# Kernel optimization log

Measured on AMD Instinct MI355X. Metric: run time of the kernel, lower is better.

## Reference

```python
"""Hybrid decoder trunk: 4 layers (YOCO-style dual path).

Layers 0..N_A-1 (mixer A): gated multi-scale retention (chunkwise recurrent) + gated memory cross-attention.
After the last A layer a single shared K/V (GQA, partial rotary) is projected from the residual stream.
Layers N_A..DEPTH-1 (mixer B): gated sliding-window GQA with learned attention sinks over the shared K/V
+ gated memory cross-attention. Sandwich RMSNorm around every layer's single mixer sub-layer.

Inputs: x (BATCH, SEQ, D_MODEL) f32, mem (BATCH, 256, D_MODEL) f32, positions (BATCH, SEQ) int32, weights.
Output: (BATCH, SEQ, D_MODEL).
"""
import jax, jax.numpy as jnp
from jax import lax
import numpy as np

D_MODEL = 2048
BATCH = 4
SEQ = 4096
DEPTH = 4

N_A = DEPTH // 2
N_B = DEPTH - N_A
RET_DIM = 256
RET_HEADS = D_MODEL // RET_DIM
RET_WIDTH = RET_HEADS * RET_DIM
RET_CHUNK = 128
RET_THETA = 10000.0
SWA_DIM = 64
SWA_HEADS = D_MODEL // SWA_DIM
SWA_KV_HEADS = SWA_HEADS // 8
SWA_WIDTH = SWA_HEADS * SWA_DIM
SWA_KV_WIDTH = SWA_KV_HEADS * SWA_DIM
WINDOW = 128
ROPE_THETA = 500000.0
ROT_DIM = SWA_DIM // 4
MEM_TOKENS = 256
MEM_HEADS = 4
MEM_DIM = D_MODEL // 8
MEM_WIDTH = MEM_HEADS * MEM_DIM
IN_A = 4 * RET_WIDTH + 2 * MEM_WIDTH
IN_B = 2 * SWA_WIDTH + 2 * MEM_WIDTH
MIX_WIDTH = RET_WIDTH + MEM_WIDTH
EPS = 1e-6


def rms_norm(x, g):
    xf = x.astype(jnp.float32)
    y = xf * lax.rsqrt(jnp.mean(xf * xf, axis=-1, keepdims=True) + EPS)
    return (y * g.astype(jnp.float32)).astype(x.dtype)


def head_rms(x):
    xf = x.astype(jnp.float32)
    return xf * lax.rsqrt(jnp.mean(xf * xf, axis=-1, keepdims=True) + EPS)


def rope(x, positions, rot_dim, theta):
    inv = theta ** (-jnp.arange(0, rot_dim, 2, dtype=jnp.float32) / rot_dim)
    ang = positions.astype(jnp.float32)[..., None] * inv
    cos = jnp.cos(ang)[:, :, None, :].astype(x.dtype)
    sin = jnp.sin(ang)[:, :, None, :].astype(x.dtype)
    half = rot_dim // 2
    x1, x2, rest = x[..., :half], x[..., half:rot_dim], x[..., rot_dim:]
    return jnp.concatenate([x1 * cos - x2 * sin, x2 * cos + x1 * sin, rest], axis=-1)


def retention_chunkwise(q, k, v):
    """Multi-scale retention, chunkwise recurrent form. q,k,v (B, S, H, d) -> (B, S, H, d) f32."""
    B, S, H, dk = q.shape
    dv = v.shape[-1]
    C = RET_CHUNK
    N = S // C
    f32 = jnp.float32
    log_gamma = jnp.log(1.0 - jnp.exp2(-5.0 - jnp.arange(H, dtype=f32)))

    def to_chunks(t):
        return t.astype(f32).reshape(B, N, C, H, t.shape[-1]).transpose(1, 0, 3, 2, 4)

    qc, kc, vc = to_chunks(q), to_chunks(k), to_chunks(v)
    idx = jnp.arange(C, dtype=f32)
    diff = idx[:, None] - idx[None, :]
    decay = jnp.where(diff[None] >= 0,
                      jnp.exp(log_gamma[:, None, None] * jnp.maximum(diff, 0.0)[None]), 0.0)
    xi = jnp.exp(log_gamma[:, None] * (idx + 1.0))[:, :, None]
    zeta = jnp.exp(log_gamma[:, None] * (C - 1.0 - idx))[:, :, None]
    g_chunk = jnp.exp(log_gamma * C)[:, None, None]

    def step(R, inp):
        q_, k_, v_ = inp
        inner = jnp.einsum('bhnd,bhmd->bhnm', q_, k_) * decay
        o = (jnp.einsum('bhnm,bhmv->bhnv', inner, v_)
             + jnp.einsum('bhnd,bhdv->bhnv', q_ * xi, R))
        R = R * g_chunk + jnp.einsum('bhmd,bhmv->bhdv', k_ * zeta, v_)
        return R, o

    R0 = jnp.zeros((B, H, dk, dv), f32)
    _, o = lax.scan(step, R0, (qc, kc, vc))
    return o.transpose(1, 0, 3, 2, 4).reshape(B, S, H, dv)


def swa_sinks(q, k, v, sinks):
    """Causal sliding-window GQA with per-head sink logits, banded 128-blocks.
    q (B,S,Hq,d), k,v (B,S,Hkv,d), sinks (Hq,) -> (B,S,Hq*d)."""
    B, S, Hq, d = q.shape
    Hkv = k.shape[2]
    G = Hq // Hkv
    W = WINDOW
    N = S // W
    qb = q.reshape(B, N, W, Hkv, G, d)
    kb = k.reshape(B, N, W, Hkv, d)
    vb = v.reshape(B, N, W, Hkv, d)
    zeros = jnp.zeros_like(kb[:, :1])
    kk = jnp.concatenate([jnp.concatenate([zeros, kb[:, :-1]], axis=1), kb], axis=2)
    vv = jnp.concatenate([jnp.concatenate([zeros, vb[:, :-1]], axis=1), vb], axis=2)
    s = jnp.einsum('bnqkgd,bnjkd->bnkgqj', qb, kk).astype(jnp.float32) * (d ** -0.5)
    qi = jnp.arange(W)[:, None] + W
    kj = jnp.arange(2 * W)[None, :]
    rel = qi - kj
    band = (rel >= 0) & (rel < W)
    not_pad = (jnp.arange(N)[:, None, None] > 0) | (kj[None] >= W)
    mask = band[None] & not_pad
    s = jnp.where(mask[None, :, None, None], s, -1e30)
    sink = sinks.astype(jnp.float32).reshape(1, 1, Hkv, G, 1, 1)
    m = jnp.maximum(jnp.max(s, axis=-1, keepdims=True), sink)
    p = jnp.exp(s - m)
    denom = jnp.sum(p, axis=-1, keepdims=True) + jnp.exp(sink - m)
    p = (p / denom).astype(v.dtype)
    o = jnp.einsum('bnkgqj,bnjkd->bnqkgd', p, vv)
    return o.reshape(B, S, Hq * d)


def mem_attention(qm, mk, mv):
    s = jnp.einsum('bshd,bmhd->bhsm', qm, mk).astype(jnp.float32) * (qm.shape[-1] ** -0.5)
    p = jax.nn.softmax(s, axis=-1).astype(mv.dtype)
    o = jnp.einsum('bhsm,bmhd->bshd', p, mv)
    return o.reshape(qm.shape[0], qm.shape[1], -1)


def setup_inputs(seed: int = 0) -> dict:
    key = jax.random.key(seed)
    ks = jax.random.split(key, 14)
    f32 = jnp.float32

    def w(k, shape, fan_in):
        return jax.random.normal(k, shape, f32) * (fan_in ** -0.5)

    x = jax.random.normal(ks[0], (BATCH, SEQ, D_MODEL), f32)
    mem = jax.random.normal(ks[1], (BATCH, MEM_TOKENS, D_MODEL), f32)
    positions = (jax.random.randint(ks[2], (BATCH, 1), 0, 1024, dtype=jnp.int32)
                 + jnp.arange(SEQ, dtype=jnp.int32)[None, :])
    pre_norm_g = 1.0 + 0.05 * jax.random.normal(ks[3], (DEPTH, D_MODEL), f32)
    post_norm_g = 1.0 + 0.05 * jax.random.normal(ks[4], (DEPTH, D_MODEL), f32)
    mem_norm_g = 1.0 + 0.05 * jax.random.normal(ks[5], (DEPTH, D_MODEL), f32)
    kv_norm_g = 1.0 + 0.05 * jax.random.normal(ks[6], (D_MODEL,), f32)
    w_in_a = w(ks[7], (N_A, D_MODEL, IN_A), D_MODEL)
    w_in_b = w(ks[8], (N_B, D_MODEL, IN_B), D_MODEL)
    w_kv_b = w(ks[9], (D_MODEL, 2 * SWA_KV_WIDTH), D_MODEL)
    sinks_b = 0.5 * jax.random.normal(ks[10], (N_B, SWA_HEADS), f32)
    w_mem_kv = w(ks[11], (DEPTH, D_MODEL, 2 * MEM_WIDTH), D_MODEL)
    w_out = w(ks[12], (DEPTH, MIX_WIDTH, D_MODEL), MIX_WIDTH)
    return {"x": x, "mem": mem, "positions": positions,
            "pre_norm_g": pre_norm_g, "post_norm_g": post_norm_g,
            "mem_norm_g": mem_norm_g, "kv_norm_g": kv_norm_g,
            "w_in_a": w_in_a, "w_in_b": w_in_b, "w_kv_b": w_kv_b,
            "sinks_b": sinks_b, "w_mem_kv": w_mem_kv, "w_out": w_out}


def reference(x, mem, positions, pre_norm_g, post_norm_g, mem_norm_g, kv_norm_g,
              w_in_a, w_in_b, w_kv_b, sinks_b, w_mem_kv, w_out):
    B, S, _ = x.shape
    M = mem.shape[1]
    h = x
    k_shared = None
    v_shared = None
    for l in range(DEPTH):
        y = rms_norm(h, pre_norm_g[l])
        mkv = rms_norm(mem, mem_norm_g[l]) @ w_mem_kv[l]
        mk = mkv[..., :MEM_WIDTH].reshape(B, M, MEM_HEADS, MEM_DIM)
        mv = mkv[..., MEM_WIDTH:].reshape(B, M, MEM_HEADS, MEM_DIM)
        if l < N_A:
            z = y @ w_in_a[l]
            q, k, v, g, qm, gm = jnp.split(
                z, np.cumsum([RET_WIDTH] * 4 + [MEM_WIDTH]).tolist(), axis=-1)
            q = rope(q.reshape(B, S, RET_HEADS, RET_DIM), positions, RET_DIM, RET_THETA)
            k = rope(k.reshape(B, S, RET_HEADS, RET_DIM), positions, RET_DIM, RET_THETA) * (RET_DIM ** -0.5)
            v = v.reshape(B, S, RET_HEADS, RET_DIM)
            o_main = head_rms(retention_chunkwise(q, k, v)).astype(x.dtype).reshape(B, S, RET_WIDTH)
        else:
            z = y @ w_in_b[l - N_A]
            q, g, qm, gm = jnp.split(
                z, np.cumsum([SWA_WIDTH, SWA_WIDTH, MEM_WIDTH]).tolist(), axis=-1)
            q = rope(q.reshape(B, S, SWA_HEADS, SWA_DIM), positions, ROT_DIM, ROPE_THETA)
            o_main = swa_sinks(q, k_shared, v_shared, sinks_b[l - N_A])
        o_main = o_main * jax.nn.silu(g)
        o_mem = mem_attention(qm.reshape(B, S, MEM_HEADS, MEM_DIM), mk, mv) * jax.nn.silu(gm)
        out = jnp.concatenate([o_main, o_mem], axis=-1) @ w_out[l]
        h = h + rms_norm(out, post_norm_g[l])
        if l == N_A - 1:
            kv = rms_norm(h, kv_norm_g) @ w_kv_b
            k_shared = rope(kv[..., :SWA_KV_WIDTH].reshape(B, S, SWA_KV_HEADS, SWA_DIM),
                            positions, ROT_DIM, ROPE_THETA)
            v_shared = kv[..., SWA_KV_WIDTH:].reshape(B, S, SWA_KV_HEADS, SWA_DIM)
    return h
```

## Files before the change

### kernel.hip

```cpp
#include <hip/hip_runtime.h>
#include <hip/hip_cooperative_groups.h>
#include <cstdio>
#include <cstdint>
#include <cmath>
namespace cg = cooperative_groups;

#ifndef MK_SINGLE
#define MK_SINGLE 1
#endif

#ifndef EN_MASK
#define EN_MASK 0xFFFF
#endif
#define EN(b) ((EN_MASK >> (b)) & 1)
#define LAS __attribute__((address_space(3)))
typedef unsigned short bf16_t;
typedef short bf16x8 __attribute__((ext_vector_type(8)));
typedef float f32x4 __attribute__((ext_vector_type(4)));
typedef float f32x2 __attribute__((ext_vector_type(2)));
typedef unsigned u32x4 __attribute__((ext_vector_type(4)));
typedef unsigned u32x2 __attribute__((ext_vector_type(2)));

constexpr int T = 16384, D = 2048, SEQ = 4096;
constexpr float EPS = 1e-6f;
// ... 320 lines not shown
#pragma unroll
    for (int k = 0; k < 4; ++k) r[k] = cvt_pk_bf16(bflo(o[k]) * silu(bflo(g[k])), bfhi(o[k]) * silu(bfhi(g[k])));
    return r;
}

__device__ __forceinline__ void sincos_f(float ang, float& c, float& s) {
    const double a = (double)ang, k = rint(a * 0.63661977236758134308);
    double r = fma(-k, 1.57079632679489661923, a); r = fma(-k, 6.123233995736766e-17, r);
    const double r2 = r * r;
    const double sn = r * (1.0 + r2 * (-1.0 / 6 + r2 * (1.0 / 120 + r2 * (-1.0 / 5040 + r2 * (1.0 / 362880 + r2 * (-1.0 / 39916800))))));
    const double cs = 1.0 + r2 * (-0.5 + r2 * (1.0 / 24 + r2 * (-1.0 / 720 + r2 * (1.0 / 40320 + r2 * (-1.0 / 3628800 + r2 * (1.0 / 479001600))))));
    const int q = ((int)k) & 3;
    const float fs = (float)sn, fc = (float)cs;
    c = (q == 0) ? fc : (q == 1) ? -fs : (q == 2) ? -fc : fs;
    s = (q == 0) ? fs : (q == 1) ? fc : (q == 2) ? -fs : -fc;
}

__device__ __forceinline__ void convert_block(const float* W, int ldw, int col0, int ncols, int K, const float* gain, bf16_t* WT, LAS float* scr, int gw, int NGW, int lane) {
    const int nblk = ncols / 32, items = (K / 64) * nblk;
    for (int it = gw; it < items; it += NGW) {
        const int kb = it / nblk, nb = it % nblk, k0 = 64 * kb, n0 = 32 * nb;
        const int c = lane & 7;
        f32x4 g0 = (f32x4){1.f, 1.f, 1.f, 1.f}, g1 = g0;
        if (gain) { g0 = *(const f32x4*)(gain + k0 + 8 * c); g1 = *(const f32x4*)(gain + k0 + 8 * c + 4); }
        const float* wp = W + (size_t)(k0 + (lane >> 5)) * ldw + col0 + n0 + (lane & 31);
        float v[32];
#pragma unroll
        for (int i = 0; i < 32; ++i) v[i] = wp[(size_t)(2 * i) * ldw];
#pragma unroll
        for (int i = 0; i < 32; ++i) scr[(2 * i + (lane >> 5)) * 33 + (lane & 31)] = v[i];
        LDS_WAIT();
#pragma unroll
        for (int j = 0; j < 4; ++j) { const int n = (lane >> 3) + 8 * j; const LAS float* s = scr + (8 * c) * 33 + n;
            u32x4 o; o.x = cvt_pk_bf16(s[0 * 33] * g0[0], s[1 * 33] * g0[1]); o.y = cvt_pk_bf16(s[2 * 33] * g0[2], s[3 * 33] * g0[3]);
            o.z = cvt_pk_bf16(s[4 * 33] * g1[0], s[5 * 33] * g1[1]); o.w = cvt_pk_bf16(s[6 * 33] * g1[2], s[7 * 33] * g1[3]);
            *(u32x4*)(WT + (size_t)(n0 + n) * K + k0 + 8 * c) = o; }
        LDS_WAIT();
    }
}

__device__ __forceinline__ void convert_layer(const Params& p, int l, LAS float* scr, int gw, int NGW, int lane) {
    int wz_ = 0; asm volatile("" : "+s"(wz_)); unsigned char* ws = p.ws + wz_;
    bf16_t* WNAT = (bf16_t*)(ws + WS_WNAT); bf16_t* WSWP = (bf16_t*)(ws + WS_WSWP); bf16_t* WOUT = (bf16_t*)(ws + WS_WOUT);
    const float* pg = p.pre_g + (size_t)l * D;
    if (l < 2) {
        const float* W = p.w_in_a + (size_t)l * D * 10240;
        convert_block(W, 10240, 2048, 2048, D, pg, WNAT, scr, gw, NGW, lane);
        convert_block(W, 10240, 6144, 2048, D, pg, WNAT + (size_t)2048 * D, scr, gw, NGW, lane);
        convert_block(W, 10240, 0, 2048, D, pg, WNAT + (size_t)4096 * D, scr, gw, NGW, lane);
        convert_block(W, 10240, 8192, 2048, D, pg, WNAT + (size_t)6144 * D, scr, gw, NGW, lane);
        convert_block(W, 10240, 4096, 2048, D, pg, WSWP + (size_t)2048 * D, scr, gw, NGW, lane);
    } else {
        const float* W = p.w_in_b + (size_t)(l - 2) * D * 6144;
        convert_block(W, 6144, 2048, 2048, D, pg, WNAT, scr, gw, NGW, lane);
        convert_block(W, 6144, 0, 2048, D, pg, WNAT + (size_t)2048 * D, scr, gw, NGW, lane);
        convert_block(W, 6144, 4096, 2048, D, pg, WNAT + (size_t)4096 * D, scr, gw, NGW, lane);
        if (l == 2) {
            convert_block(p.w_kv_b, 512, 0, 256, D, p.kv_g, WNAT + (size_t)6144 * D, scr, gw, NGW, lane);
            convert_block(p.w_kv_b, 512, 256, 256, D, p.kv_g, WSWP, scr, gw, NGW, lane);
        }
    }
    convert_block(p.w_out + (size_t)l * 3072 * D, D, 0, D, 3072, nullptr, WOUT, scr, gw, NGW, lane);
}

__device__ __forceinline__ void norm_row_bf16(const float* xrow, bf16_t* orow, int lane) {
    const f32x4* xr = (const f32x4*)xrow + lane;
    f32x4 v[8]; float s = 0.f;
#pragma unroll
    for (int j = 0; j < 8; ++j) { v[j] = xr[64 * j]; s += (v[j][0] * v[j][0] + v[j][1] * v[j][1]) + (v[j][2] * v[j][2] + v[j][3] * v[j][3]); }
    const float rs = rsqrtf(wave_sum(s, lane) * (1.f / D) + EPS);
    u32x2* o8 = (u32x2*)orow + lane;
#pragma unroll
    for (int j = 0; j < 8; ++j) { u32x2 w; w.x = cvt_pk_bf16(v[j][0] * rs, v[j][1] * rs); w.y = cvt_pk_bf16(v[j][2] * rs, v[j][3] * rs); o8[64 * j] = w; }
}

__device__ __forceinline__ void norm_row2_bf16(const float* xrow, bf16_t* orow, size_t stride, int lane) {
    f32x4 v[2][8]; float s[2] = {0.f, 0.f};
#pragma unroll
    for (int r = 0; r < 2; ++r) { const f32x4* xr = (const f32x4*)(xrow + r * stride) + lane;
#pragma unroll
        for (int j = 0; j < 8; ++j) v[r][j] = xr[64 * j]; }
#pragma unroll
    for (int r = 0; r < 2; ++r) {
#pragma unroll
        for (int j = 0; j < 8; ++j) s[r] += (v[r][j][0] * v[r][j][0] + v[r][j][1] * v[r][j][1]) + (v[r][j][2] * v[r][j][2] + v[r][j][3] * v[r][j][3]);
        const float rs = rsqrtf(wave_sum(s[r], lane) * (1.f / D) + EPS);
        u32x2* o8 = (u32x2*)(orow + r * stride) + lane;
#pragma unroll
        for (int j = 0; j < 8; ++j) { u32x2 w; w.x = cvt_pk_bf16(v[r][j][0] * rs, v[r][j][1] * rs); w.y = cvt_pk_bf16(v[r][j][2] * rs, v[r][j][3] * rs); o8[64 * j] = w; }
    }
}
__device__ __forceinline__ void phase_p0(const Params& p, LAS unsigned char* lds, int tid, int wave, int lane) {
    asm volatile("" : "+v"(lane), "+v"(tid));
    int wz_ = 0; asm volatile("" : "+s"(wz_)); unsigned char* ws = p.ws + wz_;
    const int G = gridDim.x, gw = blockIdx.x * NWAVES + wave, NGW = G * NWAVES;
    const size_t gt = (size_t)blockIdx.x * NTHREADS + tid, NT = (size_t)G * NTHREADS;
    f32x2* tabN = (f32x2*)(ws + WS_TABN); f32x2* swat = (f32x2*)(ws + WS_SWAT);
    for (size_t i = gt; i < (size_t)T * 128; i += NT) { const int tok = (int)(i >> 7), j = (int)(i & 127); float c, s; sincos_f((float)p.pos[tok] * p.inv_ret[j], c, s); tabN[i] = (f32x2){c, s}; }
    for (size_t i = gt; i < (size_t)T * 8; i += NT) { const int tok = (int)(i >> 3), j = (int)(i & 7); float c, s; sincos_f((float)p.pos[tok] * p.inv_swa[j], c, s); swat[i] = (f32x2){c, s}; }
    for (int m = gw; m < 1024; m += NGW) norm_row_bf16(p.mem + (size_t)m * D, (bf16_t*)(ws + WS_MEMN) + (size_t)m * D, lane);
    for (int m = gw; m < T; m += 2 * NGW) norm_row2_bf16(p.x + (size_t)m * D, (bf16_t*)(ws + WS_YN) + (size_t)m * D, (size_t)NGW * D, lane);
    LAS float* scr = (LAS float*)(lds + wave * 16384);
    for (int l = 0; l < 4; ++l) {
        convert_block(p.w_mem_kv + (size_t)l * D * 2048, 2048, 0, 1024, D, p.mem_g + (size_t)l * D, (bf16_t*)(ws + WS_WMK) + (size_t)l * 1024 * D, scr, gw, NGW, lane);
        convert_block(p.w_mem_kv + (size_t)l * D * 2048, 2048, 1024, 1024, D, p.mem_g + (size_t)l * D, (bf16_t*)(ws + WS_WMV) + (size_t)l * 1024 * D, scr, gw, NGW, lane);
    }
    convert_layer(p, 0, scr, gw, NGW, lane);
}

__device__ __forceinline__ void phase_norm(const Params& p, int l, LAS unsigned char* lds, int wave, int lane) {
    asm volatile("" : "+v"(lane));
    int wz_ = 0; asm volatile("" : "+s"(wz_)); unsigned char* ws = p.ws + wz_;
    const int gw = blockIdx.x * NWAVES + wave, NGW = gridDim.x * NWAVES;
    const bf16_t* OUTH = (const bf16_t*)(ws + WS_OUTF); bf16_t* YN = (bf16_t*)(ws + WS_YN);
    const float* hin = ((l == 0) ? p.x : p.out) + wz_; float* hout = p.out + wz_;
    f32x4 pg[8];
#pragma unroll
    for (int j = 0; j < 8; ++j) pg[j] = *((const f32x4*)(p.post_g + wz_ + (size_t)l * D) + lane + 64 * j);
    for (int m0 = gw; m0 < T; m0 += 2 * NGW) {
        f32x4 o[2][8], h[2][8];
#pragma unroll
        for (int r = 0; r < 2; ++r) { const int m = m0 + r * NGW;
            const u32x2* orow = (const u32x2*)(OUTH + (size_t)m * D) + lane; const f32x4* hrow = (const f32x4*)(hin + (size_t)m * D) + lane;
#pragma unroll
            for (int j = 0; j < 8; ++j) { const u32x2 ow = orow[64 * j]; o[r][j] = (f32x4){bflo(ow.x), bfhi(ow.x), bflo(ow.y), bfhi(ow.y)}; h[r][j] = hrow[64 * j]; } }
#pragma unroll
        for (int r = 0; r < 2; ++r) { const int m = m0 + r * NGW;
            float s = 0.f;
#pragma unroll
            for (int j = 0; j < 8; ++j) s += (o[r][j][0] * o[r][j][0] + o[r][j][1] * o[r][j][1]) + (o[r][j][2] * o[r][j][2] + o[r][j][3] * o[r][j][3]);
            const float rs = rsqrtf(wave_sum(s, lane) * (1.f / D) + EPS);
            float s2 = 0.f;
#pragma unroll
            for (int j = 0; j < 8; ++j) { h[r][j] = h[r][j] + o[r][j] * rs * pg[j]; s2 += (h[r][j][0] * h[r][j][0] + h[r][j][1] * h[r][j][1]) + (h[r][j][2] * h[r][j][2] + h[r][j][3] * h[r][j][3]); }
            f32x4* drow = (f32x4*)(hout + (size_t)m * D) + lane;
#pragma unroll
            for (int j = 0; j < 8; ++j) drow[64 * j] = h[r][j];
            if (l < 3) {
                const float rs2 = rsqrtf(wave_sum(s2, lane) * (1.f / D) + EPS);
                u32x2* o8 = (u32x2*)(YN + (size_t)m * D) + lane;
#pragma unroll
                for (int j = 0; j < 8; ++j) { u32x2 w; w.x = cvt_pk_bf16(h[r][j][0] * rs2, h[r][j][1] * rs2); w.y = cvt_pk_bf16(h[r][j][2] * rs2, h[r][j][3] * rs2); o8[64 * j] = w; }
            }
        }
    }
    if (l < 3) convert_layer(p, l + 1, (LAS float*)(lds + wave * 16384), gw, NGW, lane);
}

typedef short v4i16_t __attribute__((ext_vector_type(4)));
__device__ __forceinline__ unsigned mulh2(unsigned a, pg8::f16x2_t z) { const pg8::f16x2_t r = __builtin_bit_cast(pg8::f16x2_t, a) * z; return __builtin_bit_cast(unsigned, r); }
__device__ __forceinline__ v4i16_t lds_tr(const LAS unsigned char* p) { return __builtin_amdgcn_ds_read_tr16_b64_v4i16((LAS v4i16_t*)p); }
__device__ __forceinline__ void scan_unit(const bf16_t* Zk, const bf16_t* KVT, bf16_t* RT, LAS unsigned char* lds, int u, int wave, int lane) {
    asm volatile("" : "+v"(lane));
    const int b = u >> 6, h = (u >> 3) & 7, sl = u & 7, fr = lane & 15, fq = lane >> 4;
    const int dk0 = wave * 32, dv0 = sl * 32;
    const float lg = logf(1.f - exp2f(-5.f - (float)h));
    const float gch = expf(lg * 128.f);
    constexpr int KP = 80;
    const int krow = lane >> 2, kcc = lane & 3;
    const bf16_t* kbase = Zk + (size_t)(b * SEQ + krow) * 8192 + h * 256 + dk0 + kcc * 8;
    const bf16_t* vbase = KVT + (size_t)(2048 + h * 256 + dv0 + fr) * T + b * SEQ + fq * 8;
    bf16_t* rbase = RT + (size_t)((b * 8 + h) * 32) * 65536 + (size_t)(dv0 + fr) * 256 + dk0 + 4 * fq;
    LAS unsigned char* kl = lds + wave * (128 * KP);
    const int kst = krow * KP + kcc * 16;
    const int ktr = (8 * fq + (fr >> 2)) * KP + (fr & 3) * 8;
    pg8::f16x2_t zz[8];
#pragma unroll
    for (int k = 0; k < 8; ++k) { const _Float16 z = (_Float16)expf(lg * (float)(127 - (krow + 16 * k))); zz[k] = (pg8::f16x2_t){z, z}; }
    f32x4 acc[2][2];
#pragma unroll
    for (int a = 0; a < 2; ++a)
#pragma unroll
        for (int c = 0; c < 2; ++c) acc[a][c] = (f32x4){0.f, 0.f, 0.f, 0.f};
    u32x4 k0[8], k1[8]; bf16x8 b0[2][4], b1[2][4];
#define SC_LOAD(K_, B_, n_) do { _Pragma("unroll") for (int k_ = 0; k_ < 8; ++k_) K_[k_] = *(const u32x4*)(kbase + (size_t)((n_) * 128 + 16 * k_) * 8192); \
        _Pragma("unroll") for (int t_ = 0; t_ < 2; ++t_) _Pragma("unroll") for (int k_ = 0; k_ < 4; ++k_) B_[t_][k_] = ldg8(vbase + (size_t)(t_ * 16) * T + (n_) * 128 + k_ * 32); } while (0)
#define SC_STORE(n_) do { _Pragma("unroll") for (int mt_ = 0; mt_ < 2; ++mt_) _Pragma("unroll") for (int nt_ = 0; nt_ < 2; ++nt_) { u32x2 w_; \
        w_.x = cvt_pk_bf16(acc[mt_][nt_][0], acc[mt_][nt_][1]); w_.y = cvt_pk_bf16(acc[mt_][nt_][2], acc[mt_][nt_][3]); \
        *(u32x2*)(rbase + (size_t)(n_) * 65536 + nt_ * 16 * 256 + mt_ * 16) = w_; } } while (0)
#define SC_COMP(K_, B_) do { \
        _Pragma("unroll") for (int k_ = 0; k_ < 8; ++k_) { const u32x4 s_ = K_[k_]; u32x4 t_; t_.x = mulh2(s_.x, zz[k_]); t_.y = mulh2(s_.y, zz[k_]); t_.z = mulh2(s_.z, zz[k_]); t_.w = mulh2(s_.w, zz[k_]); \
            *(LAS u32x4*)(kl + kst + k_ * 16 * KP) = t_; } \
        LDS_WAIT(); \
        bf16x8 A_[2][4]; \
        _Pragma("unroll") for (int mt_ = 0; mt_ < 2; ++mt_) _Pragma("unroll") for (int k_ = 0; k_ < 4; ++k_) { \
            const v4i16_t lo_ = lds_tr(kl + ktr + (k_ * 32) * KP + mt_ * 32), hi_ = lds_tr(kl + ktr + (k_ * 32 + 4) * KP + mt_ * 32); \
            A_[mt_][k_] = (bf16x8){lo_.x, lo_.y, lo_.z, lo_.w, hi_.x, hi_.y, hi_.z, hi_.w}; } \
        LDS_WAIT(); \
        _Pragma("unroll") for (int mt_ = 0; mt_ < 2; ++mt_) _Pragma("unroll") for (int nt_ = 0; nt_ < 2; ++nt_) { acc[mt_][nt_] = acc[mt_][nt_] * gch; \
        _Pragma("unroll") for (int k_ = 0; k_ < 4; ++k_) acc[mt_][nt_] = mfma16(A_[mt_][k_], B_[nt_][k_], acc[mt_][nt_]); } } while (0)
    SC_LOAD(k0, b0, 0);
    for (int n = 0; n < 32; n += 2) {
        SC_STORE(n);
        if (n < 30) SC_LOAD(k1, b1, n + 1);
        SC_COMP(k0, b0);
        SC_STORE(n + 1);
        if (n < 30) { SC_LOAD(k0, b0, n + 2); SC_COMP(k1, b1); }
    }
#undef SC_LOAD
#undef SC_STORE
#undef SC_COMP
}

__device__ __forceinline__ void retc_unit(const Params& p, int u, LAS unsigned char* lds, int tid, int wave, int lane) {
    asm volatile("" : "+v"(lane), "+v"(tid));
    int wz_ = 0; asm volatile("" : "+s"(wz_)); unsigned char* ws = p.ws + wz_;
    bf16_t* Z = (bf16_t*)(ws + WS_Z); const bf16_t* KVT = (const bf16_t*)(ws + WS_KVT); const bf16_t* RT = (const bf16_t*)(ws + WS_RT);
    const int b = u >> 8, h = (u >> 5) & 7, n = u & 31, fr = lane & 15, fq = lane >> 4;
    const int tok0 = b * SEQ + n * 128, q0 = wave * 16;
    const float lg = logf(1.f - exp2f(-5.f - (float)h));
    LAS unsigned char* X = lds; LAS unsigned char* Y = lds + REG_B;
    bf16x8 qf[8];
#pragma unroll
    for (int ks = 0; ks < 8; ++ks) qf[ks] = ldg8(Z + (size_t)(tok0 + q0 + fr) * 8192 + 4096 + h * 256 + ks * 32 + fq * 8);
    const unsigned char* rt = (const unsigned char*)(RT + (size_t)((b * 8 + h) * 32 + n) * 65536);
    __syncthreads();
    stage_tile<128, 512, 544>(X, rt, 512, tid);
    stage_tile<128, 512, 544>(Y, rt + 128 * 512, 512, tid);
    __syncthreads();
    f32x4 acc[16];
#pragma unroll
    for (int nt = 0; nt < 16; ++nt) acc[nt] = (f32x4){0.f, 0.f, 0.f, 0.f};
#pragma unroll
    for (int nt = 0; nt < 16; ++nt) {
        const LAS unsigned char* rp = (nt < 8 ? X : Y) + ((nt & 7) * 16 + fr) * 544 + fq * 16;
#pragma unroll
        for (int ks = 0; ks < 8; ++ks) acc[nt] = mfma16(qf[ks], lds8(rp + ks * 64), acc[nt]);
    }
    {
        f32x4 xi;
#pragma unroll
        for (int i = 0; i < 4; ++i) xi[i] = expf(lg * (float)(q0 + 4 * fq + i + 1));
#pragma unroll
        for (int nt = 0; nt < 16; ++nt) acc[nt] = acc[nt] * xi;
    }
    __syncthreads();
    stage_tile<128, 512, 544>(X, (const unsigned char*)(Z + (size_t)tok0 * 8192 + h * 256), 8192 * 2, tid);
    stage_tile<256, 256, 288>(Y, (const unsigned char*)(KVT + (size_t)(2048 + h * 256) * T + tok0), (size_t)T * 2, tid);
    __syncthreads();
    f32x4 s[8];
#pragma unroll
    for (int nt = 0; nt < 8; ++nt) {
        s[nt] = (f32x4){0.f, 0.f, 0.f, 0.f};
        const LAS unsigned char* kp = X + (nt * 16 + fr) * 544 + fq * 16;
#pragma unroll
        for (int ks = 0; ks < 8; ++ks) s[nt] = mfma16(lds8(kp + ks * 64), qf[ks], s[nt]);
    }
    __syncthreads();
    LAS unsigned char* Pw = X + wave * 9216;
    {
        const float lg2 = lg * 1.4426950408889634f; const int qpos = q0 + fr;
#pragma unroll
        for (int nt = 0; nt < 8; ++nt) {
            f32x4 v;
#pragma unroll
            for (int i = 0; i < 4; ++i) { const int d = qpos - (nt * 16 + 4 * fq + i); v[i] = d >= 0 ? s[nt][i] * exp2f(lg2 * (float)d) : 0.f; }
            u32x2 w; w.x = cvt_pk_bf16(v[0], v[1]); w.y = cvt_pk_bf16(v[2], v[3]);
            *(LAS u32x2*)(Pw + fr * 288 + (nt * 16 + 4 * fq) * 2) = w;
        }
    }
    LDS_WAIT();
#pragma unroll
    for (int ks = 0; ks < 4; ++ks) {
        const bf16x8 pf = lds8(Pw + fr * 288 + ks * 64 + fq * 16);
#pragma unroll
        for (int nt = 0; nt < 16; ++nt) acc[nt] = mfma16(pf, lds8(Y + (nt * 16 + fr) * 288 + ks * 64 + fq * 16), acc[nt]);
    }
    u32x4 gvr[8];
#pragma unroll
    for (int k = 0; k < 8; ++k) { const int c = lane + 64 * k, row = c >> 5, cc = c & 31;
        gvr[k] = *(const u32x4*)(Z + (size_t)(tok0 + q0 + row) * 8192 + h * 256 + cc * 8 + 2048); }
    f32x4 ss = (f32x4){0.f, 0.f, 0.f, 0.f};
#pragma unroll
    for (int nt = 0; nt < 16; ++nt) ss = ss + acc[nt] * acc[nt];
#pragma unroll
    for (int o = 1; o < 16; o <<= 1)
#pragma unroll
        for (int i = 0; i < 4; ++i) ss[i] += shx(ss[i], o, lane);
    f32x4 rs;
#pragma unroll
    for (int i = 0; i < 4; ++i) rs[i] = rsqrtf(ss[i] * (1.f / 256.f) + EPS);
    LDS_WAIT();
#pragma unroll
    for (int nt = 0; nt < 16; ++nt)
#pragma unroll
        for (int i = 0; i < 4; ++i) *(LAS unsigned short*)(Pw + (4 * fq + i) * 544 + (nt * 16 + fr) * 2) = f2bf(acc[nt][i] * rs[i]);
    LDS_WAIT();
#pragma unroll
    for (int k = 0; k < 8; ++k) {
        const int c = lane + 64 * k, row = c >> 5, cc = c & 31;
        const u32x4 ov = *(const LAS u32x4*)(Pw + row * 544 + cc * 16);
        const size_t ro = (size_t)(tok0 + q0 + row) * 8192 + h * 256 + cc * 8;
        *(u32x4*)(Z + ro + 4096) = gate8(ov, gvr[k]);
    }
}

__device__ __forceinline__ void memattn_unit(const Params& p, int l, int u, int zld, int qcol0, LAS unsigned char* lds, int tid, int wave, int lane) {
    asm volatile("" : "+v"(lane), "+v"(tid));
    int wz_ = 0; asm volatile("" : "+s"(wz_)); unsigned char* ws = p.ws + wz_;
    bf16_t* Z = (bf16_t*)(ws + WS_Z); const bf16_t* MK = (const bf16_t*)(ws + WS_MK); const bf16_t* MVT = (const bf16_t*)(ws + WS_MVT);
    const int b = u >> 7, hm = (u >> 5) & 3, qb = u & 31, fr = lane & 15, fq = lane >> 4;
    const int tok0 = b * SEQ + qb * 128, q0 = wave * 16, qcol = qcol0 + hm * 256, gcol = qcol + 1024;
    LAS unsigned char* X = lds; LAS unsigned char* Y = lds + REG_B;
    bf16x8 qf[8];
#pragma unroll
    for (int ks = 0; ks < 8; ++ks) qf[ks] = ldg8(Z + (size_t)(tok0 + q0 + fr) * zld + qcol + ks * 32 + fq * 8);
    const unsigned char* mk = (const unsigned char*)(MK + (size_t)(b * 256) * 4096 + l * 1024 + hm * 256);
    const unsigned char* mv = (const unsigned char*)(MVT + (size_t)(l * 1024 + hm * 256) * 1024 + b * 256);
    __syncthreads();
    stage_tile<128, 512, 544>(X, mk, 4096 * 2, tid);
    stage_tile<128, 512, 544>(Y, mk + (size_t)128 * 4096 * 2, 4096 * 2, tid);
    __syncthreads();
    f32x4 s[16];
#pragma unroll
    for (int nt = 0; nt < 16; ++nt) {
        s[nt] = (f32x4){0.f, 0.f, 0.f, 0.f};
        const LAS unsigned char* kp = (nt < 8 ? X : Y) + ((nt & 7) * 16 + fr) * 544 + fq * 16;
#pragma unroll
        for (int ks = 0; ks < 8; ++ks) s[nt] = mfma16(lds8(kp + ks * 64), qf[ks], s[nt]);
    }
    float mx = -3.0e38f;
#pragma unroll
    for (int nt = 0; nt < 16; ++nt)
#pragma unroll
        for (int i = 0; i < 4; ++i) mx = fmaxf(mx, s[nt][i]);
    mx = fmaxf(mx, shx(mx, 16, lane)); mx = fmaxf(mx, shx(mx, 32, lane));
    float sum = 0.f;
#pragma unroll
    for (int nt = 0; nt < 16; ++nt)
#pragma unroll
        for (int i = 0; i < 4; ++i) { s[nt][i] = __expf((s[nt][i] - mx) * 0.0625f); sum += s[nt][i]; }
    sum += shx(sum, 16, lane); sum += shx(sum, 32, lane);
    const float inv = 1.f / sum;
    __syncthreads();
    LAS unsigned char* Pw = Y + wave * 9216;
#pragma unroll
    for (int nt = 0; nt < 16; ++nt) { u32x2 w; w.x = cvt_pk_bf16(s[nt][0] * inv, s[nt][1] * inv); w.y = cvt_pk_bf16(s[nt][2] * inv, s[nt][3] * inv);
        *(LAS u32x2*)(Pw + fr * 544 + (nt * 16 + 4 * fq) * 2) = w; }
    stage_tile<128, 512, 544>(X, mv, 1024 * 2, tid);
    __syncthreads();
    f32x4 acc[16];
#pragma unroll
    for (int nt = 0; nt < 16; ++nt) acc[nt] = (f32x4){0.f, 0.f, 0.f, 0.f};
#pragma unroll
    for (int ks = 0; ks < 8; ++ks) {
        const bf16x8 pf = lds8(Pw + fr * 544 + ks * 64 + fq * 16);
#pragma unroll
        for (int nt = 0; nt < 8; ++nt) acc[nt] = mfma16(pf, lds8(X + (nt * 16 + fr) * 544 + ks * 64 + fq * 16), acc[nt]);
    }
    __syncthreads();
    stage_tile<128, 512, 544>(X, mv + (size_t)128 * 1024 * 2, 1024 * 2, tid);
    __syncthreads();
#pragma unroll
    for (int ks = 0; ks < 8; ++ks) {
        const bf16x8 pf = lds8(Pw + fr * 544 + ks * 64 + fq * 16);
#pragma unroll
        for (int nt = 0; nt < 8; ++nt) acc[8 + nt] = mfma16(pf, lds8(X + (nt * 16 + fr) * 544 + ks * 64 + fq * 16), acc[8 + nt]);
    }
    u32x4 gvm[8];
#pragma unroll
    for (int k = 0; k < 8; ++k) { const int c = lane + 64 * k, row = c >> 5, cc = c & 31;
        gvm[k] = *(const u32x4*)(Z + (size_t)(tok0 + q0 + row) * zld + gcol + cc * 8); }
    LDS_WAIT();
#pragma unroll
    for (int nt = 0; nt < 16; ++nt)
#pragma unroll
        for (int i = 0; i < 4; ++i) *(LAS unsigned short*)(Pw + (4 * fq + i) * 544 + (nt * 16 + fr) * 2) = f2bf(acc[nt][i]);
    LDS_WAIT();
#pragma unroll
    for (int k = 0; k < 8; ++k) {
        const int c = lane + 64 * k, row = c >> 5, cc = c & 31;
        const u32x4 ov = *(const LAS u32x4*)(Pw + row * 544 + cc * 16);
        const size_t ro = (size_t)(tok0 + q0 + row) * zld;
        *(u32x4*)(Z + ro + qcol + cc * 8) = gate8(ov, gvm[k]);
    }
}

__device__ __forceinline__ void swa_unit(const Params& p, int lb, int u, LAS unsigned char* lds, int tid, int wave, int lane) {
    asm volatile("" : "+v"(lane), "+v"(tid));
    int wz_ = 0; asm volatile("" : "+s"(wz_)); unsigned char* ws = p.ws + wz_;
    bf16_t* Z = (bf16_t*)(ws + WS_Z); const bf16_t* KS = (const bf16_t*)(ws + WS_KS); const bf16_t* VST = (const bf16_t*)(ws + WS_VST);
    const int b = u >> 7, kvh = (u >> 5) & 3, n = u & 31, fr = lane & 15, fq = lane >> 4;
    const int tok0 = b * SEQ + n * 128, hq = kvh * 8 + wave;
    const float sink = p.sinks[lb * 32 + hq];
    LAS unsigned char* X = lds; LAS unsigned char* Y = lds + 40960; LAS unsigned char* Pw = lds + 75776 + wave * 8704;
    __syncthreads();
    {
#pragma unroll
        for (int k = 0; k < 4; ++k) { const int c = tid + k * NTHREADS, r = c >> 3, cc = c & 7; u32x4 v = (u32x4){0u, 0u, 0u, 0u};
            if (n > 0 || r >= 128) v = *(const u32x4*)(KS + (size_t)(tok0 - 128 + r) * 256 + kvh * 64 + cc * 8);
            *(LAS u32x4*)(X + r * 160 + cc * 16) = v; }
#pragma unroll
        for (int k = 0; k < 4; ++k) { const int c = tid + k * NTHREADS, r = c >> 5, cc = c & 31; u32x4 v = (u32x4){0u, 0u, 0u, 0u};
            if (n > 0 || cc >= 16) v = *(const u32x4*)(VST + (size_t)(kvh * 64 + r) * T + tok0 - 128 + cc * 8);
            *(LAS u32x4*)(Y + r * 544 + cc * 16) = v; }
    }
    __syncthreads();
    for (int mt = 0; mt < 8; ++mt) {
        bf16x8 qf[2];
#pragma unroll
        for (int ks = 0; ks < 2; ++ks) qf[ks] = ldg8(Z + (size_t)(tok0 + mt * 16 + fr) * 6144 + 2048 + hq * 64 + ks * 32 + fq * 8);
        u32x4 gvs[2];
#pragma unroll
        for (int k = 0; k < 2; ++k) { const int c = lane + 64 * k, row = c >> 3, cc = c & 7; gvs[k] = *(const u32x4*)(Z + (size_t)(tok0 + mt * 16 + row) * 6144 + hq * 64 + cc * 8); }
        f32x4 s[16];
#pragma unroll
        for (int nt = 0; nt < 16; ++nt) {
            s[nt] = (f32x4){0.f, 0.f, 0.f, 0.f};
#pragma unroll
            for (int ks = 0; ks < 2; ++ks) s[nt] = mfma16(lds8(X + (nt * 16 + fr) * 160 + ks * 64 + fq * 16), qf[ks], s[nt]);
        }
        const int iq = mt * 16 + fr;
        float mx = -3.0e38f;
#pragma unroll
        for (int nt = 0; nt < 16; ++nt)
#pragma unroll
            for (int i = 0; i < 4; ++i) { const int jk = nt * 16 + 4 * fq + i, rel = iq + 128 - jk; const bool valid = rel >= 0 && rel < 128 && (n > 0 || jk >= 128);
                s[nt][i] = valid ? s[nt][i] * 0.125f : -1e30f; mx = fmaxf(mx, s[nt][i]); }
        mx = fmaxf(mx, shx(mx, 16, lane)); mx = fmaxf(mx, shx(mx, 32, lane));
        mx = fmaxf(mx, sink);
        float sum = 0.f;
#pragma unroll
        for (int nt = 0; nt < 16; ++nt)
#pragma unroll
            for (int i = 0; i < 4; ++i) { s[nt][i] = __expf(s[nt][i] - mx); sum += s[nt][i]; }
        sum += shx(sum, 16, lane); sum += shx(sum, 32, lane);
        const float inv = 1.f / (sum + __expf(sink - mx));
#pragma unroll
        for (int nt = 0; nt < 16; ++nt) { u32x2 w; w.x = cvt_pk_bf16(s[nt][0] * inv, s[nt][1] * inv); w.y = cvt_pk_bf16(s[nt][2] * inv, s[nt][3] * inv);
            *(LAS u32x2*)(Pw + fr * 544 + (nt * 16 + 4 * fq) * 2) = w; }
        LDS_WAIT();
        f32x4 acc[4];
#pragma unroll
        for (int nt = 0; nt < 4; ++nt) acc[nt] = (f32x4){0.f, 0.f, 0.f, 0.f};
#pragma unroll
        for (int ks = 0; ks < 8; ++ks) {
            const bf16x8 pf = lds8(Pw + fr * 544 + ks * 64 + fq * 16);
#pragma unroll
            for (int nt = 0; nt < 4; ++nt) acc[nt] = mfma16(pf, lds8(Y + (nt * 16 + fr) * 544 + ks * 64 + fq * 16), acc[nt]);
        }
        LDS_WAIT();
#pragma unroll
        for (int nt = 0; nt < 4; ++nt)
#pragma unroll
            for (int i = 0; i < 4; ++i) *(LAS unsigned short*)(Pw + (4 * fq + i) * 160 + (nt * 16 + fr) * 2) = f2bf(acc[nt][i]);
        LDS_WAIT();
#pragma unroll
        for (int k = 0; k < 2; ++k) {
            const int c = lane + 64 * k, row = c >> 3, cc = c & 7;
            const u32x4 ov = *(const LAS u32x4*)(Pw + row * 160 + cc * 16);
            const size_t ro = (size_t)(tok0 + mt * 16 + row) * 6144 + hq * 64 + cc * 8;
            *(u32x4*)(Z + ro + 2048) = gate8(ov, gvs[k]);
        }
        LDS_WAIT();
    }
}

__device__ __forceinline__ void l2_flush_part(const float* base, size_t wg_bytes, int iters, int bid, int tid) {
    const u32x4* src = (const u32x4*)((const unsigned char*)base + (size_t)bid * wg_bytes) + tid;
    unsigned a = 0;
    {
        u32x4 v[8];
#pragma unroll
        for (int i = 0; i < 8; ++i) v[i] = src[i * 512];
#pragma unroll
        for (int i = 0; i < 8; ++i) a ^= v[i].x ^ v[i].y ^ v[i].z ^ v[i].w;
    }
#pragma unroll 1
    for (int i0 = 8; i0 < iters; i0 += 8) {
        asm volatile("s_waitcnt vmcnt(0)" ::: "memory");
        u32x4 v[8];
#pragma unroll
        for (int i = 0; i < 8; ++i) v[i] = src[(i0 + i) * 512];
#pragma unroll
        for (int i = 0; i < 8; ++i) a ^= (unsigned)__hip_atomic_load((const unsigned long long*)(src + (i0 - 8 + i) * 512), __ATOMIC_RELAXED, __HIP_MEMORY_SCOPE_AGENT);
#pragma unroll
        for (int i = 0; i < 8; ++i) a ^= v[i].x ^ v[i].y ^ v[i].z ^ v[i].w;
    }
    asm volatile("s_waitcnt vmcnt(0)" ::: "memory");
#pragma unroll
    for (int i = 0; i < 8; ++i) a ^= (unsigned)__hip_atomic_load((const unsigned long long*)(src + (iters - 8 + i) * 512), __ATOMIC_RELAXED, __HIP_MEMORY_SCOPE_AGENT);
    asm volatile("" :: "v"(a));
}
__device__ __noinline__ void l2_flush_x(const float* x, int bid, int tid) { l2_flush_part(x, 262144, 32, bid, tid); }
__device__ __forceinline__ void l2_flush(const Params& p, int bid, int tid) { l2_flush_x(p.x, bid, tid); return;
    l2_flush_part(p.x, 262144, 32, bid, tid);
}

#define XB_TMO      128
#define XB_XCNT(j)  (256  + 64 * (j))
#define XB_XSUB(j)  (1280 + 64 * (j))
#define XB_XGEN(j)  (2304 + 64 * (j))
#define XB_TOP      3328
#define XB_TOPGEN   3392
#define XCD_BAR_WORDS 3456
#define XB_SPIN_CAP (1u << 18)
__device__ __forceinline__ unsigned xb_ld(unsigned* p)              { return __hip_atomic_load(p, __ATOMIC_RELAXED, __HIP_MEMORY_SCOPE_AGENT); }
__device__ __forceinline__ unsigned xb_add(unsigned* p, unsigned v) { return __hip_atomic_fetch_add(p, v, __ATOMIC_RELAXED, __HIP_MEMORY_SCOPE_AGENT); }
__device__ __forceinline__ unsigned xb_xcc_id() { return (unsigned)__builtin_amdgcn_s_getreg((3 << 11) | 20) & 0xFu; }
#define XB_SPIN(cond, bar) do { unsigned _sp = 0; while (cond) { __builtin_amdgcn_s_sleep(1); \
    if ((++_sp & 255u) == 0u) { if (xb_ld(&(bar)[XB_TMO])) break; if (_sp > XB_SPIN_CAP) { atomicAdd(&(bar)[XB_TMO], 1u); break; } } } } while (0)
struct XcdBarrier { unsigned* bar; unsigned x; volatile LAS unsigned* st; };
__device__ __forceinline__ void xcd_barrier_complete(unsigned* bar, unsigned x, unsigned& nloc, unsigned& nx) {
    const unsigned G = gridDim.x * gridDim.y * gridDim.z;
    unsigned sum, cnt, mine, sp = 0u;
    for (;;) {
        sum = 0u; cnt = 0u; mine = 0u;
#pragma unroll
        for (unsigned j = 0; j < 16; ++j) { const unsigned c = xb_ld(&bar[XB_XCNT(j)]); sum += c; cnt += (c > 0u) ? 1u : 0u; mine = (j == x) ? c : mine; }
        if (sum == G) break;
        __builtin_amdgcn_s_sleep(1);
        if ((++sp & 255u) == 0u) { if (xb_ld(&bar[XB_TMO])) break; if (sp > XB_SPIN_CAP) { atomicAdd(&bar[XB_TMO], 1u); break; } }
    }
    nloc = mine > 0u ? mine : 1u; nx = cnt > 0u ? cnt : 1u;
}
__device__ __forceinline__ void xcd_barrier(const XcdBarrier& b) {
    asm volatile("s_waitcnt vmcnt(0)" ::: "memory");
    __syncthreads();
    if (threadIdx.x == 0) {
        unsigned* bar = b.bar;
        __builtin_amdgcn_s_waitcnt(0);
        unsigned nloc = b.st[0], nx = b.st[1];
        if (nloc == 0u) { xcd_barrier_complete(bar, b.x, nloc, nx); b.st[0] = nloc; b.st[1] = nx; }
        const unsigned old = xb_add(&bar[XB_XSUB(b.x)], 1u);
        const unsigned gen = old / nloc;
        if (old + 1u == (gen + 1u) * nloc) {
            __builtin_amdgcn_fence(__ATOMIC_RELEASE, "agent");
            asm volatile("s_waitcnt vmcnt(0)" ::: "memory");
            const unsigned og = xb_add(&bar[XB_TOP], 1u);
            const unsigned tg = og / nx;
            if (og + 1u == (tg + 1u) * nx) xb_add(&bar[XB_TOPGEN], 1u);
            else XB_SPIN(xb_ld(&bar[XB_TOPGEN]) == tg, bar);
            __builtin_amdgcn_fence(__ATOMIC_ACQUIRE, "agent");
            xb_add(&bar[XB_XGEN(b.x)], 1u);
            asm volatile("s_waitcnt vmcnt(0)" ::: "memory");
        } else {
            XB_SPIN(xb_ld(&bar[XB_XGEN(b.x)]) == gen, bar);
            __builtin_amdgcn_fence(__ATOMIC_ACQUIRE, "agent");
            asm volatile("s_waitcnt vmcnt(0)" ::: "memory");
        }
    }
    __syncthreads();
}
__global__ void __launch_bounds__(NTHREADS, 2) yoco_fwd(Params p) {
    extern __shared__ __attribute__((aligned(16))) unsigned char lds_raw[];
    LAS unsigned char* lds = (LAS unsigned char*)lds_raw;
    const int tid = threadIdx.x, lane = tid & 63, wave = __builtin_amdgcn_readfirstlane(tid >> 6);
    const int G = gridDim.x, bid = blockIdx.x;
    const int lo = p.ph_lo, hi = p.ph_hi;
    int ph = 0;
    int xrank;
    XcdBarrier xbar;
    {
        LAS unsigned* slot = (LAS unsigned*)(lds + 147456);
        xbar.bar = (unsigned*)(p.ws + 16384); xbar.x = xb_xcc_id(); xbar.st = (volatile LAS unsigned*)(lds + 147456 + 16);
        if (tid == 0) { slot[0] = xb_add(&xbar.bar[XB_XCNT(xbar.x)], 1u); slot[4] = 0u; slot[5] = 0u; }
        __syncthreads();
        xrank = __builtin_amdgcn_readfirstlane((int)(slot[0] & 31u));
        __syncthreads();
    }
#define IN_PH() (ph >= lo && ph < hi)
#if MK_SINGLE
#define SEAM(FL) do { if (ph >= lo && ph + 1 < hi) { asm volatile("s_waitcnt vmcnt(0)" ::: "memory"); if (FL) { l2_flush(p, xrank, tid); asm volatile("s_waitcnt vmcnt(0)" ::: "memory"); } if (lo < 0) cg::this_grid().sync();     xcd_barrier(xbar); } ++ph; } while (0)
#else
#define SEAM(FL) do { ++ph; } while (0)
#endif
#define LOCAL_PTRS() int wz_ = 0; asm volatile("" : "+s"(wz_)); unsigned char* ws = p.ws + wz_; \
    bf16_t* YN = (bf16_t*)(ws + WS_YN); bf16_t* Z = (bf16_t*)(ws + WS_Z); bf16_t* WNAT = (bf16_t*)(ws + WS_WNAT); bf16_t* WSWP = (bf16_t*)(ws + WS_WSWP); bf16_t* WOUT = (bf16_t*)(ws + WS_WOUT); \
    (void)YN; (void)Z; (void)WNAT; (void)WSWP; (void)WOUT

    if (EN(0) && IN_PH()) phase_p0(p, lds, tid, wave, lane);
    SEAM(true);

    for (int l = 0; l < 4; ++l) {
        const bool isA = l < 2;
        if (IN_PH()) {
            LOCAL_PTRS();
            if (isA) {
                if (EN(1)) { pg8::Gemm g{YN, WNAT, T, 8192, D, D, D}; pg8::StaticOrder S; S.init(T, 8192, G, bid);
                  EpiNat E{Z, 8192, 16, (const f32x4*)(ws + WS_TABN), 0, -1, nullptr, nullptr};
                  pg8::gemm_phase<EpiNat, true>(lds, g, S, E); }
                if (EN(2)) { pg8::Gemm g{WSWP + (size_t)2048 * D, YN, 2048, T, D, D, D}; pg8::StaticOrder S; S.init(2048, T, G, bid);
                  EpiSwp E{(bf16_t*)(ws + WS_KVT) + (size_t)2048 * T, T, 0, nullptr, nullptr};
                  pg8::gemm_phase<EpiSwp, true>(lds, g, S, E); }
                if (EN(3) && l == 0) {
                    { pg8::Gemm g{(const bf16_t*)(ws + WS_MEMN), (const bf16_t*)(ws + WS_WMK), 1024, 4096, D, D, D}; pg8::StaticOrder S; S.init(1024, 4096, G, bid);
                      EpiNat E{(bf16_t*)(ws + WS_MK), 4096, 0, nullptr, 0, -1, nullptr, nullptr};
                      pg8::gemm_phase<EpiNat, true>(lds, g, S, E); }
                    { pg8::Gemm g{(const bf16_t*)(ws + WS_WMV), (const bf16_t*)(ws + WS_MEMN), 4096, 1024, D, D, D}; pg8::StaticOrder S; S.init(4096, 1024, G, (bid + 192) & 255);
                      EpiSwp E{(bf16_t*)(ws + WS_MVT), 1024, 0, nullptr, nullptr};
                      pg8::gemm_phase<EpiSwp, true>(lds, g, S, E); }
                }
            } else if (EN(4)) {
                const int N = (l == 2) ? 6400 : 6144;
                { pg8::Gemm g{YN, WNAT, T, N, D, D, D}; pg8::StaticOrder S; S.init(T, N, G, bid);
                  EpiNat E{Z, 6144, 0, nullptr, 8, (l == 2) ? 24 : -1, (bf16_t*)(ws + WS_KS), (const f32x4*)(ws + WS_SWAT)};
                  pg8::gemm_phase<EpiNat, true>(lds, g, S, E); }
                if (l == 2) {
                    pg8::Gemm g{WSWP, YN, 256, T, D, D, D}; pg8::StaticOrder S; S.init(256, T, G, (bid + 192) & 255);
                    EpiSwp E{(bf16_t*)(ws + WS_VST), T, 0, nullptr, nullptr};
                    pg8::gemm_phase<EpiSwp, true>(lds, g, S, E);
                }
            }
        }
        SEAM(true);
        if (isA) {
            if (IN_PH()) {
                LOCAL_PTRS();
                if (EN(5)) { __syncthreads(); for (int u = bid; u < 256; u += G) scan_unit(Z, (const bf16_t*)(ws + WS_KVT), (bf16_t*)(ws + WS_RT), lds, u, wave, lane); }
                if (EN(6)) for (int u = bid; u < 512; u += G) memattn_unit(p, l, u, 8192, 6144, lds, tid, wave, lane);
            }
            SEAM(true);
            if (EN(7) && IN_PH()) { for (int u = bid; u < 1024; u += G) retc_unit(p, u, lds, tid, wave, lane); }
            SEAM(false);
        } else {
            if (IN_PH()) {
                if (EN(8)) for (int u = bid; u < 512; u += G) swa_unit(p, l - 2, u, lds, tid, wave, lane);
                if (EN(6)) for (int u = bid; u < 512; u += G) memattn_unit(p, l, u, 6144, 4096, lds, tid, wave, lane);
            }
            SEAM(true);
        }
        if (EN(9) && IN_PH()) {
            LOCAL_PTRS();
            __syncthreads();
            pg8::StaticOrder S; S.init(T, D, G, bid);
            EpiNat E{(bf16_t*)(ws + WS_OUTF), D, 0, nullptr, 0, -1, nullptr, nullptr};
            if (isA) { pg8::Gemm g{Z + 4096, WOUT, T, D, 3072, 8192, 3072}; pg8::gemm_phase<EpiNat, true>(lds, g, S, E); }
            else     { pg8::Gemm g{Z + 2048, WOUT, T, D, 3072, 6144, 3072}; pg8::gemm_phase<EpiNat, true>(lds, g, S, E); }
        }
        SEAM(isA);
        if (EN(10) && IN_PH()) { __syncthreads(); phase_norm(p, l, lds, wave, lane); }
        SEAM(false);
    }
}
constexpr int N_PHASES = 1 + 2 * 5 + 2 * 4;
#ifndef PROBE_PH
#define PROBE_PH -1
#endif
// ... 52 lines not shown
```

Measured before the change: 4.344 ms.

## Share decay-scaled K tile across waves with double-buffered LDS in retention scan

The retention state scan previously had each wave load and decay-scale its own 32-column slice of K into a private LDS region. Now all threads cooperatively load the full 128x256 K chunk once into a shared, double-buffered LDS tile, and each wave reads its slice via transposed LDS reads. Workgroup barriers separate the pipeline stages. The L2 flush helper is also restructured into a simpler single loop and inlined, which may change how much memory-level parallelism it exposes. The change adds larger LDS use and block-wide syncs in exchange for more coalesced global loads and overlap of the next chunk's K load with the current MFMA compute.

```diff
diff --git a/kernel.hip b/kernel.hip
--- a/kernel.hip
+++ b/kernel.hip
@@ -496,18 +496,18 @@
 __device__ __forceinline__ v4i16_t lds_tr(const LAS unsigned char* p) { return __builtin_amdgcn_ds_read_tr16_b64_v4i16((LAS v4i16_t*)p); }
 __device__ __forceinline__ void scan_unit(const bf16_t* Zk, const bf16_t* KVT, bf16_t* RT, LAS unsigned char* lds, int u, int wave, int lane) {
     asm volatile("" : "+v"(lane));
+    const int tid = wave * 64 + lane;
     const int b = u >> 6, h = (u >> 3) & 7, sl = u & 7, fr = lane & 15, fq = lane >> 4;
     const int dk0 = wave * 32, dv0 = sl * 32;
     const float lg = logf(1.f - exp2f(-5.f - (float)h));
     const float gch = expf(lg * 128.f);
-    constexpr int KP = 80;
-    const int krow = lane >> 2, kcc = lane & 3;
-    const bf16_t* kbase = Zk + (size_t)(b * SEQ + krow) * 8192 + h * 256 + dk0 + kcc * 8;
+    constexpr int KP = 528, KB = 128 * KP;
+    const int krow = tid >> 5, kcc = tid & 31;
+    const bf16_t* kbase = Zk + (size_t)(b * SEQ + krow) * 8192 + h * 256 + kcc * 8;
     const bf16_t* vbase = KVT + (size_t)(2048 + h * 256 + dv0 + fr) * T + b * SEQ + fq * 8;
     bf16_t* rbase = RT + (size_t)((b * 8 + h) * 32) * 65536 + (size_t)(dv0 + fr) * 256 + dk0 + 4 * fq;
-    LAS unsigned char* kl = lds + wave * (128 * KP);
     const int kst = krow * KP + kcc * 16;
-    const int ktr = (8 * fq + (fr >> 2)) * KP + (fr & 3) * 8;
+    const int ktr = (8 * fq + (fr >> 2)) * KP + dk0 * 2 + (fr & 3) * 8;
     pg8::f16x2_t zz[8];
 #pragma unroll
     for (int k = 0; k < 8; ++k) { const _Float16 z = (_Float16)expf(lg * (float)(127 - (krow + 16 * k))); zz[k] = (pg8::f16x2_t){z, z}; }
@@ -516,32 +516,36 @@
     for (int a = 0; a < 2; ++a)
 #pragma unroll
         for (int c = 0; c < 2; ++c) acc[a][c] = (f32x4){0.f, 0.f, 0.f, 0.f};
-    u32x4 k0[8], k1[8]; bf16x8 b0[2][4], b1[2][4];
-#define SC_LOAD(K_, B_, n_) do { _Pragma("unroll") for (int k_ = 0; k_ < 8; ++k_) K_[k_] = *(const u32x4*)(kbase + (size_t)((n_) * 128 + 16 * k_) * 8192); \
-        _Pragma("unroll") for (int t_ = 0; t_ < 2; ++t_) _Pragma("unroll") for (int k_ = 0; k_ < 4; ++k_) B_[t_][k_] = ldg8(vbase + (size_t)(t_ * 16) * T + (n_) * 128 + k_ * 32); } while (0)
+    u32x4 kr[8]; bf16x8 b0[2][4], b1[2][4];
+#define SC_LOADK(n_) do { _Pragma("unroll") for (int k_ = 0; k_ < 8; ++k_) kr[k_] = *(const u32x4*)(kbase + (size_t)((n_) * 128 + 16 * k_) * 8192); } while (0)
+#define SC_PUTK(buf_) do { _Pragma("unroll") for (int k_ = 0; k_ < 8; ++k_) { const u32x4 s_ = kr[k_]; u32x4 t_; t_.x = mulh2(s_.x, zz[k_]); t_.y = mulh2(s_.y, zz[k_]); t_.z = mulh2(s_.z, zz[k_]); t_.w = mulh2(s_.w, zz[k_]); \
+        *(LAS u32x4*)(lds + (buf_) * KB + kst + k_ * 16 * KP) = t_; } } while (0)
+#define SC_LOADB(B_, n_) do { _Pragma("unroll") for (int t_ = 0; t_ < 2; ++t_) _Pragma("unroll") for (int k_ = 0; k_ < 4; ++k_) B_[t_][k_] = ldg8(vbase + (size_t)(t_ * 16) * T + (n_) * 128 + k_ * 32); } while (0)
 #define SC_STORE(n_) do { _Pragma("unroll") for (int mt_ = 0; mt_ < 2; ++mt_) _Pragma("unroll") for (int nt_ = 0; nt_ < 2; ++nt_) { u32x2 w_; \
         w_.x = cvt_pk_bf16(acc[mt_][nt_][0], acc[mt_][nt_][1]); w_.y = cvt_pk_bf16(acc[mt_][nt_][2], acc[mt_][nt_][3]); \
         *(u32x2*)(rbase + (size_t)(n_) * 65536 + nt_ * 16 * 256 + mt_ * 16) = w_; } } while (0)
-#define SC_COMP(K_, B_) do { \
-        _Pragma("unroll") for (int k_ = 0; k_ < 8; ++k_) { const u32x4 s_ = K_[k_]; u32x4 t_; t_.x = mulh2(s_.x, zz[k_]); t_.y = mulh2(s_.y, zz[k_]); t_.z = mulh2(s_.z, zz[k_]); t_.w = mulh2(s_.w, zz[k_]); \
-            *(LAS u32x4*)(kl + kst + k_ * 16 * KP) = t_; } \
-        LDS_WAIT(); \
-        bf16x8 A_[2][4]; \
-        _Pragma("unroll") for (int mt_ = 0; mt_ < 2; ++mt_) _Pragma("unroll") for (int k_ = 0; k_ < 4; ++k_) { \
-            const v4i16_t lo_ = lds_tr(kl + ktr + (k_ * 32) * KP + mt_ * 32), hi_ = lds_tr(kl + ktr + (k_ * 32 + 4) * KP + mt_ * 32); \
-            A_[mt_][k_] = (bf16x8){lo_.x, lo_.y, lo_.z, lo_.w, hi_.x, hi_.y, hi_.z, hi_.w}; } \
-        LDS_WAIT(); \
-        _Pragma("unroll") for (int mt_ = 0; mt_ < 2; ++mt_) _Pragma("unroll") for (int nt_ = 0; nt_ < 2; ++nt_) { acc[mt_][nt_] = acc[mt_][nt_] * gch; \
-        _Pragma("unroll") for (int k_ = 0; k_ < 4; ++k_) acc[mt_][nt_] = mfma16(A_[mt_][k_], B_[nt_][k_], acc[mt_][nt_]); } } while (0)
-    SC_LOAD(k0, b0, 0);
-    for (int n = 0; n < 32; n += 2) {
-        SC_STORE(n);
-        if (n < 30) SC_LOAD(k1, b1, n + 1);
-        SC_COMP(k0, b0);
-        SC_STORE(n + 1);
-        if (n < 30) { SC_LOAD(k0, b0, n + 2); SC_COMP(k1, b1); }
-    }
-#undef SC_LOAD
+#define SC_COMP(buf_, B_) do { \
+        _Pragma("unroll") for (int mt_ = 0; mt_ < 2; ++mt_) { bf16x8 A_[4]; \
+            _Pragma("unroll") for (int k_ = 0; k_ < 4; ++k_) { \
+                const v4i16_t lo_ = lds_tr(lds + (buf_) * KB + ktr + (k_ * 32) * KP + mt_ * 32), hi_ = lds_tr(lds + (buf_) * KB + ktr + (k_ * 32 + 4) * KP + mt_ * 32); \
+                A_[k_] = (bf16x8){lo_.x, lo_.y, lo_.z, lo_.w, hi_.x, hi_.y, hi_.z, hi_.w}; } \
+            _Pragma("unroll") for (int nt_ = 0; nt_ < 2; ++nt_) { acc[mt_][nt_] = acc[mt_][nt_] * gch; \
+                _Pragma("unroll") for (int k_ = 0; k_ < 4; ++k_) acc[mt_][nt_] = mfma16(A_[k_], B_[nt_][k_], acc[mt_][nt_]); } } \
+        } while (0)
+    SC_LOADK(0); SC_LOADB(b0, 0);
+    SC_PUTK(0);
+    SC_LOADK(1);
+    __syncthreads();
+    for (int n = 0; n < 30; n += 2) {
+        SC_STORE(n);     SC_LOADB(b1, n + 1); SC_COMP(0, b0); SC_PUTK(1); SC_LOADK(n + 2); __syncthreads();
+        SC_STORE(n + 1); SC_LOADB(b0, n + 2); SC_COMP(1, b1); SC_PUTK(0); if (n + 3 <= 30) SC_LOADK(n + 3); __syncthreads();
+    }
+    SC_STORE(30); SC_COMP(0, b0);
+    SC_STORE(31);
+    __syncthreads();
+#undef SC_LOADK
+#undef SC_PUTK
+#undef SC_LOADB
 #undef SC_STORE
 #undef SC_COMP
 }
@@ -803,31 +807,20 @@
 __device__ __forceinline__ void l2_flush_part(const float* base, size_t wg_bytes, int iters, int bid, int tid) {
     const u32x4* src = (const u32x4*)((const unsigned char*)base + (size_t)bid * wg_bytes) + tid;
     unsigned a = 0;
-    {
+#pragma unroll 1
+    for (int i0 = 0; i0 < iters; i0 += 8) {
         u32x4 v[8];
 #pragma unroll
-        for (int i = 0; i < 8; ++i) v[i] = src[i * 512];
+        for (int i = 0; i < 8; ++i) v[i] = src[(i0 + i) * 512];
 #pragma unroll
         for (int i = 0; i < 8; ++i) a ^= v[i].x ^ v[i].y ^ v[i].z ^ v[i].w;
-    }
-#pragma unroll 1
-    for (int i0 = 8; i0 < iters; i0 += 8) {
         asm volatile("s_waitcnt vmcnt(0)" ::: "memory");
-        u32x4 v[8];
-#pragma unroll
-        for (int i = 0; i < 8; ++i) v[i] = src[(i0 + i) * 512];
-#pragma unroll
-        for (int i = 0; i < 8; ++i) a ^= (unsigned)__hip_atomic_load((const unsigned long long*)(src + (i0 - 8 + i) * 512), __ATOMIC_RELAXED, __HIP_MEMORY_SCOPE_AGENT);
-#pragma unroll
-        for (int i = 0; i < 8; ++i) a ^= v[i].x ^ v[i].y ^ v[i].z ^ v[i].w;
-    }
-    asm volatile("s_waitcnt vmcnt(0)" ::: "memory");
-#pragma unroll
-    for (int i = 0; i < 8; ++i) a ^= (unsigned)__hip_atomic_load((const unsigned long long*)(src + (iters - 8 + i) * 512), __ATOMIC_RELAXED, __HIP_MEMORY_SCOPE_AGENT);
+#pragma unroll
+        for (int i = 0; i < 8; ++i) a ^= (unsigned)__hip_atomic_load((const unsigned long long*)(src + (i0 + i) * 512), __ATOMIC_RELAXED, __HIP_MEMORY_SCOPE_AGENT);
+    }
     asm volatile("" :: "v"(a));
 }
-__device__ __noinline__ void l2_flush_x(const float* x, int bid, int tid) { l2_flush_part(x, 262144, 32, bid, tid); }
-__device__ __forceinline__ void l2_flush(const Params& p, int bid, int tid) { l2_flush_x(p.x, bid, tid); return;
+__device__ __forceinline__ void l2_flush(const Params& p, int bid, int tid) {
     l2_flush_part(p.x, 262144, 32, bid, tid);
 }
 
```

Result: no change. 4.273 ms (-1.6%).
